# Optimization experiments

Measured on AMD Instinct MI355X. Metric: run time of the kernel, lower is better.

Reference implementation:

```python
"""Hybrid bidirectional encoder trunk: interleaved S5 / RG-LRU token mixers, PEER product-key expert channel mixer,
DeepNorm post-LayerNorm, Gemma-3n style gated per-layer input embeddings.

Inputs:
  x_prompt (BATCH, SEQ, D_MODEL), x_sample (DEC_BATCH, DEC_SEQ, D_MODEL)
  p_prompt (DEPTH, BATCH, SEQ, PLE_DIM), p_sample (DEPTH, DEC_BATCH, DEC_SEQ, PLE_DIM)
  shared weights (see setup_inputs)
Outputs: (y_prompt (BATCH, SEQ, D_MODEL), y_sample (DEC_BATCH, DEC_SEQ, D_MODEL))
"""
import math
import jax, jax.numpy as jnp
from jax import lax

D_MODEL = 1024
BATCH = 8
SEQ = 4096
DEPTH = 2
DEC_BATCH = 16
DEC_SEQ = 2048

PLE_DIM = 256
N_MIXERS = 2
N_S5_LAYERS = (DEPTH + 1) // 2
N_RG_LAYERS = DEPTH // 2
S5_WIDTH = D_MODEL
S5_GROUP = 16
S5_GROUPS = S5_WIDTH // S5_GROUP
S5_STATE = 64
S5_DT_MIN = 1e-3
S5_DT_MAX = 1e-1
RG_WIDTH = D_MODEL
RG_BLOCKS = 4
RG_BLOCK = RG_WIDTH // RG_BLOCKS
RG_CONV = 4
RG_CONV_LEFT = 1
RG_C = 8.0
PEER_HEADS = 8
PEER_NKEYS = 128
PEER_EXPERTS = PEER_NKEYS * PEER_NKEYS
PEER_QDIM = 256
PEER_HALF = PEER_QDIM // 2
PEER_TOPK = 16
PEER_CHUNK = 512
ALPHA = (2 * DEPTH) ** 0.25
BETA = (8 * DEPTH) ** -0.25
LN_EPS = 1e-5


F32 = jnp.float32


def _layernorm(x, g, b):
    xf = x.astype(F32)
    mu = jnp.mean(xf, axis=-1, keepdims=True)
    var = jnp.mean(jnp.square(xf - mu), axis=-1, keepdims=True)
    return ((xf - mu) * lax.rsqrt(var + LN_EPS) * g.astype(F32) + b.astype(F32)).astype(x.dtype)


def _cplx_combine(left, right):
    a1r, a1i, b1r, b1i = left
    a2r, a2i, b2r, b2i = right
    return (a1r * a2r - a1i * a2i,
            a1r * a2i + a1i * a2r,
            a2r * b1r - a2i * b1i + b2r,
            a2r * b1i + a2i * b1r + b2i)


def _real_combine(left, right):
    a1, b1 = left
    a2, b2 = right
    return (a1 * a2, a2 * b1 + b2)


def _s5_direction(ug, lam_re, lam_im, log_step, b_re, b_im, c_re, c_im, reverse):
    L = ug.shape[1]
    step = jnp.exp(log_step.astype(F32))[:, None]
    lr = lam_re.astype(F32)
    li = lam_im.astype(F32)
    mag = jnp.exp(lr * step)
    ang = li * step
    ar = mag * jnp.cos(ang)
    ai = mag * jnp.sin(ang)
    den = lr * lr + li * li
    zr = ar - 1.0
    qr = (zr * lr + ai * li) / den
    qi = (ai * lr - zr * li) / den
    br = b_re.astype(F32)
    bi = b_im.astype(F32)
    bbr = qr[..., None] * br - qi[..., None] * bi
    bbi = qr[..., None] * bi + qi[..., None] * br
    bu_r = jnp.einsum('blgc,gpc->blgp', ug, bbr)
    bu_i = jnp.einsum('blgc,gpc->blgp', ug, bbi)
    a_r = jnp.broadcast_to(ar, (1, L) + ar.shape)
    a_i = jnp.broadcast_to(ai, (1, L) + ai.shape)
    _, _, h_r, h_i = lax.associative_scan(_cplx_combine, (a_r, a_i, bu_r, bu_i), reverse=reverse, axis=1)
    return (jnp.einsum('blgp,gcp->blgc', h_r, c_re.astype(F32))
            - jnp.einsum('blgp,gcp->blgc', h_i, c_im.astype(F32)))


def _s5_mixer(x, w_in, lam_re, lam_im, log_step, b_re, b_im, c_re, c_im, d_skip, w_glu):
    bsz, L, _ = x.shape
    u = (x @ w_in).astype(F32)
    ug = u.reshape(bsz, L, S5_GROUPS, S5_GROUP)
    y = (_s5_direction(ug, lam_re[0], lam_im[0], log_step[0], b_re[0], b_im[0], c_re[0], c_im[0], False)
         + _s5_direction(ug, lam_re[1], lam_im[1], log_step[1], b_re[1], b_im[1], c_re[1], c_im[1], True))
    y = y.reshape(bsz, L, S5_WIDTH) + d_skip.astype(F32) * u
    h = jax.nn.gelu(y).astype(x.dtype)
    val, gate = jnp.split(h @ w_glu, 2, axis=-1)
    return val * jax.nn.sigmoid(gate)


def _rg_direction(cf, cb, w_a, b_a, w_x, b_x, lam, reverse):
    shape = cf.shape
    r_gate = jax.nn.sigmoid(jnp.einsum('blhi,hij->blhj', cb, w_a.astype(F32)).reshape(shape) + b_a.astype(F32))
    i_gate = jax.nn.sigmoid(jnp.einsum('blhi,hij->blhj', cb, w_x.astype(F32)).reshape(shape) + b_x.astype(F32))
    log_a = -RG_C * r_gate * jax.nn.softplus(-lam.astype(F32))
    a = jnp.exp(log_a)
    b = jnp.sqrt(-jnp.expm1(2.0 * log_a)) * (i_gate * cf)
    _, h = lax.associative_scan(_real_combine, (a, b), reverse=reverse, axis=1)
    return h


def _rg_mixer(x, w_in, conv_w, conv_b, w_ga, b_ga, w_gx, b_gx, lam, w_out):
    bsz, L, _ = x.shape
    g, r = jnp.split(x @ w_in, 2, axis=-1)
    rp = jnp.pad(r, ((0, 0), (RG_CONV_LEFT, RG_CONV - 1 - RG_CONV_LEFT), (0, 0)))
    c = conv_b + sum(rp[:, k:k + L] * conv_w[k] for k in range(RG_CONV))
    cf = c.astype(F32)
    cb = cf.reshape(bsz, L, RG_BLOCKS, RG_BLOCK)
    h = (_rg_direction(cf, cb, w_ga[0], b_ga[0], w_gx[0], b_gx[0], lam[0], False)
         + _rg_direction(cf, cb, w_ga[1], b_ga[1], w_gx[1], b_gx[1], lam[1], True))
    y = h.astype(x.dtype) * jax.nn.gelu(g)
    return y @ w_out


def _peer(x, w_q, subkeys, u_tab, v_tab):
    bsz, L, D = x.shape
    T = bsz * L
    xt = x.reshape(T, D)
    q = (xt @ w_q).astype(F32).reshape(T, PEER_HEADS, 2, PEER_HALF)
    s = jnp.einsum('thcd,cnd->thcn', q, subkeys.astype(F32))
    sv, si = lax.top_k(s, PEER_TOPK)
    cand_s = (sv[:, :, 0, :, None] + sv[:, :, 1, None, :]).reshape(T, PEER_HEADS, PEER_TOPK * PEER_TOPK)
    cand_e = (si[:, :, 0, :, None] * PEER_NKEYS + si[:, :, 1, None, :]).reshape(T, PEER_HEADS, PEER_TOPK * PEER_TOPK)
    top_s, top_p = lax.top_k(cand_s, PEER_TOPK)
    experts = jnp.take_along_axis(cand_e, top_p, axis=-1).reshape(T, PEER_HEADS * PEER_TOPK)
    gates = jax.nn.softmax(top_s, axis=-1).reshape(T, PEER_HEADS * PEER_TOPK)
    chunk = math.gcd(T, PEER_CHUNK)
    n_blocks = T // chunk

    def expert_block(args):
        xc, ec, gc = args
        act = jax.nn.gelu(jnp.einsum('ckd,cd->ck', u_tab[ec], xc).astype(F32))
        return jnp.einsum('ck,ckd->cd', (gc * act).astype(xc.dtype), v_tab[ec])

    out = lax.map(expert_block, (xt.reshape(n_blocks, chunk, D),
                                 experts.reshape(n_blocks, chunk, PEER_HEADS * PEER_TOPK),
                                 gates.reshape(n_blocks, chunk, PEER_HEADS * PEER_TOPK)))
    return out.reshape(bsz, L, D)


def _trunk(x, p, s5, rg, ln, peer, ple):
    ln1_g, ln1_b, ln2_g, ln2_b = ln
    peer_w_q, peer_subkeys, peer_u, peer_v = peer
    ple_w_proj, ple_w_gate = ple
    for i in range(DEPTH):
        j = i // N_MIXERS
        if i % N_MIXERS == 0:
            mix = _s5_mixer(x, *(w[j] for w in s5))
        else:
            mix = _rg_mixer(x, *(w[j] for w in rg))
        x = _layernorm(ALPHA * x + mix, ln1_g[i], ln1_b[i])
        x = _layernorm(ALPHA * x + _peer(x, peer_w_q[i], peer_subkeys[i], peer_u[i], peer_v[i]), ln2_g[i], ln2_b[i])
        x = x + (p[i] @ ple_w_proj[i]) * jax.nn.sigmoid(x @ ple_w_gate[i])
    return x


def setup_inputs(seed: int = 0) -> dict:
    key = jax.random.key(seed)
    ks = jax.random.split(key, 40)

    def nrm(k, shape, scale):
        return jax.random.normal(k, shape, F32) * scale

    NA, NB, D = N_S5_LAYERS, N_RG_LAYERS, D_MODEL
    G, P, GC = S5_GROUPS, S5_STATE, S5_GROUP
    lam_im_base = math.pi * jnp.arange(P, dtype=F32)
    u_rg = jax.random.uniform(ks[10], (NB, 2, RG_WIDTH), F32, 0.9, 0.999)
    a_rg = u_rg ** (1.0 / RG_C)
    inputs = {
        'x_prompt': nrm(ks[0], (BATCH, SEQ, D), 1.0),
        'x_sample': nrm(ks[1], (DEC_BATCH, DEC_SEQ, D), 1.0),
        'p_prompt': nrm(ks[2], (DEPTH, BATCH, SEQ, PLE_DIM), 1.0),
        'p_sample': nrm(ks[3], (DEPTH, DEC_BATCH, DEC_SEQ, PLE_DIM), 1.0),
        's5_w_in': nrm(ks[4], (NA, D, S5_WIDTH), D ** -0.5),
        's5_lam_re': -0.5 + nrm(ks[5], (NA, 2, G, P), 0.01),
        's5_lam_im': lam_im_base + nrm(ks[6], (NA, 2, G, P), 0.01),
        's5_log_step': jax.random.uniform(ks[7], (NA, 2, G), F32, math.log(S5_DT_MIN), math.log(S5_DT_MAX)),
        's5_b_re': nrm(ks[8], (NA, 2, G, P, GC), (2 * GC) ** -0.5),
        's5_b_im': nrm(ks[9], (NA, 2, G, P, GC), (2 * GC) ** -0.5),
        's5_c_re': nrm(ks[11], (NA, 2, G, GC, P), (2 * P) ** -0.5),
        's5_c_im': nrm(ks[12], (NA, 2, G, GC, P), (2 * P) ** -0.5),
        's5_d': nrm(ks[13], (NA, S5_WIDTH), 1.0),
        's5_w_glu': jnp.concatenate([nrm(ks[14], (NA, S5_WIDTH, D), BETA * S5_WIDTH ** -0.5),
                                     nrm(ks[15], (NA, S5_WIDTH, D), S5_WIDTH ** -0.5)], axis=-1),
        'rg_w_in': nrm(ks[16], (NB, D, 2 * RG_WIDTH), D ** -0.5),
        'rg_conv_w': nrm(ks[17], (NB, RG_CONV, RG_WIDTH), RG_CONV ** -0.5),
        'rg_conv_b': nrm(ks[18], (NB, RG_WIDTH), 0.01),
        'rg_w_gate_a': nrm(ks[19], (NB, 2, RG_BLOCKS, RG_BLOCK, RG_BLOCK), RG_BLOCK ** -0.5),
        'rg_b_gate_a': nrm(ks[20], (NB, 2, RG_WIDTH), 0.01),
        'rg_w_gate_x': nrm(ks[21], (NB, 2, RG_BLOCKS, RG_BLOCK, RG_BLOCK), RG_BLOCK ** -0.5),
        'rg_b_gate_x': nrm(ks[22], (NB, 2, RG_WIDTH), 0.01),
        'rg_lambda': jnp.log(a_rg) - jnp.log1p(-a_rg),
        'rg_w_out': nrm(ks[23], (NB, RG_WIDTH, D), BETA * RG_WIDTH ** -0.5),
        'ln1_g': 1.0 + nrm(ks[24], (DEPTH, D), 0.01),
        'ln1_b': nrm(ks[25], (DEPTH, D), 0.01),
        'ln2_g': 1.0 + nrm(ks[26], (DEPTH, D), 0.01),
        'ln2_b': nrm(ks[27], (DEPTH, D), 0.01),
        'peer_w_q': nrm(ks[28], (DEPTH, D, PEER_HEADS * PEER_QDIM), D ** -0.5),
        'peer_subkeys': nrm(ks[29], (DEPTH, 2, PEER_NKEYS, PEER_HALF), PEER_HALF ** -0.5),
        'peer_u': nrm(ks[30], (DEPTH, PEER_EXPERTS, D), D ** -0.5),
        'peer_v': nrm(ks[31], (DEPTH, PEER_EXPERTS, D), BETA * PEER_HEADS ** -0.5),
        'ple_w_proj': nrm(ks[32], (DEPTH, PLE_DIM, D), PLE_DIM ** -0.5),
        'ple_w_gate': nrm(ks[33], (DEPTH, D, D), D ** -0.5),
    }
    return inputs


def reference(x_prompt, x_sample, p_prompt, p_sample,
              s5_w_in, s5_lam_re, s5_lam_im, s5_log_step, s5_b_re, s5_b_im, s5_c_re, s5_c_im, s5_d, s5_w_glu,
              rg_w_in, rg_conv_w, rg_conv_b, rg_w_gate_a, rg_b_gate_a, rg_w_gate_x, rg_b_gate_x, rg_lambda, rg_w_out,
              ln1_g, ln1_b, ln2_g, ln2_b,
              peer_w_q, peer_subkeys, peer_u, peer_v,
              ple_w_proj, ple_w_gate):
    s5 = (s5_w_in, s5_lam_re, s5_lam_im, s5_log_step, s5_b_re, s5_b_im, s5_c_re, s5_c_im, s5_d, s5_w_glu)
    rg = (rg_w_in, rg_conv_w, rg_conv_b, rg_w_gate_a, rg_b_gate_a, rg_w_gate_x, rg_b_gate_x, rg_lambda, rg_w_out)
    ln = (ln1_g, ln1_b, ln2_g, ln2_b)
    peer = (peer_w_q, peer_subkeys, peer_u, peer_v)
    ple = (ple_w_proj, ple_w_gate)
    y_prompt = _trunk(x_prompt, p_prompt, s5, rg, ln, peer, ple)
    y_sample = _trunk(x_sample, p_sample, s5, rg, ln, peer, ple)
    return (y_prompt, y_sample)
```

## Files before the change

### kernel.hip

```cpp
#include <hip/hip_runtime.h>
#include <hip/hip_cooperative_groups.h>
#include <cstdio>
namespace cg = cooperative_groups;

#ifndef COOP
#define COOP 1
#endif

typedef unsigned short u16;
typedef unsigned int u32;
using bf16x8 = __attribute__((ext_vector_type(8))) short;
using f32x4 = __attribute__((ext_vector_type(4))) float;
typedef float f2 __attribute__((ext_vector_type(2)));

#define DEVI __device__ __forceinline__

constexpr int TS = 32768;
constexpr float ALPHA = 1.41421356237309515f;
constexpr float LN_EPS = 1e-5f;
constexpr size_t MBy = 1ull << 20;

constexpr size_t OFF_WS5IN = 0;
constexpr size_t OFF_WGLU = 2 * MBy;
constexpr size_t OFF_WRGIN = 6 * MBy;
constexpr size_t OFF_WGATES = 10 * MBy;
constexpr size_t OFF_WRGOUT = 12 * MBy;
constexpr size_t OFF_WQ = 14 * MBy;
constexpr size_t OFF_SK = 22 * MBy;
constexpr size_t OFF_WPROJ = 23 * MBy;
constexpr size_t OFF_WPG = 24 * MBy;
constexpr size_t OFF_UB = 28 * MBy;
constexpr size_t OFF_VB = 60 * MBy;
constexpr size_t OFF_UB8 = OFF_UB;
constexpr size_t OFF_VB8 = OFF_UB + 16 * MBy;
constexpr size_t OFF_SCL = OFF_UB + 32 * MBy;
constexpr size_t OFF_ACT = 92 * MBy;
constexpr size_t OFF_XB = OFF_ACT;
constexpr size_t OFF_KEYS = OFF_ACT + 64 * MBy;
constexpr size_t OFF_IDX = OFF_ACT + 96 * MBy;
constexpr size_t OFF_GATE = OFF_ACT + 112 * MBy;
constexpr size_t OFF_SU = OFF_ACT + 128 * MBy;
constexpr size_t OFF_AP = OFF_ACT;
constexpr size_t OFF_HLOC = OFF_ACT + 104 * MBy;
constexpr size_t OFF_HB = OFF_ACT + 192 * MBy;
constexpr size_t OFF_GG = OFF_ACT;
constexpr size_t OFF_R = OFF_ACT + 64 * MBy;
constexpr size_t OFF_C = OFF_ACT + 128 * MBy;
constexpr size_t OFF_AB = OFF_ACT + 192 * MBy;
constexpr size_t OFF_AGG = OFF_ACT + 448 * MBy;
constexpr size_t OFF_CAR = OFF_ACT + 464 * MBy;
constexpr size_t OFF_BT1 = OFF_ACT + 472 * MBy;
constexpr size_t OFF_WST = OFF_BT1 + 48 * MBy;
constexpr size_t OFF_KTAB = OFF_WST + 16 * MBy;
constexpr size_t OFF_POW = OFF_KTAB + 4 * MBy;
constexpr size_t OFF_BBAR = OFF_POW + 3 * MBy;
constexpr size_t OFF_BAR = OFF_BBAR + 1 * MBy;
constexpr size_t WS_END = OFF_BAR + 1 * MBy;

constexpr int LDS_BYTES = 36864 + 32768;

struct Params {
  const float* in[33];
  float* out;
  unsigned char* ws;
};

// ... 375 lines not shown

DEVI void phase_s5_main(const Params& p, unsigned char* smem) {
  const u16* AP = (const u16*)(p.ws + OFF_AP);
  const u16* BT1 = (const u16*)(p.ws + OFF_BT1);
  u16* HB = (u16*)(p.ws + OFF_HB);
  const float* dsk = p.in[12];
  const int lane = threadIdx.x & 63, wave = threadIdx.x >> 6, wm = wave >> 1, wn = wave & 1;
  for (int tile = blockIdx.x; tile < 64 * 32; tile += gridDim.x) {
    const int g = tile >> 5, m0 = ((tile >> 2) & 7) * 128, n0 = (tile & 3) * 128;
    gemm_tile_dma(AP + ((size_t)g * 1024 + m0) * 768, 768, BT1 + ((size_t)g * 512 + n0) * 768, 768, 768, smem, [&](f32x4 (&acc)[4][4]) {
      const float dv = dsk[g * 16 + (lane & 15)];
#pragma unroll
      for (int i = 0; i < 4; ++i)
#pragma unroll
        for (int j = 0; j < 4; ++j)
#pragma unroll
          for (int r = 0; r < 4; ++r) {
            const int chunk = m0 + wm * 64 + i * 16 + (lane >> 4) * 4 + r;
            const int n = n0 + wn * 64 + j * 16 + (lane & 15);
            const float u = bf2f(AP[((size_t)g * 1024 + chunk) * 768 + n]);
            const float y = acc[i][j][r] + dv * u;
            HB[((size_t)chunk * 32 + (n >> 4)) * 1024 + g * 16 + (lane & 15)] = f2bf(gelu_(y));
          }
    });
  }
}

DEVI void phase_s5_glu(const Params& p, int s, unsigned char* smem) {
  const u16* HB = (const u16*)(p.ws + OFF_HB);
  const u16* Wt = (const u16*)(p.ws + OFF_WGLU);
  const float* Xin = p.in[s];
  float* Xo = p.out + (size_t)s * TS * 1024;
  const int lane = threadIdx.x & 63, wave = threadIdx.x >> 6, wm = wave >> 1, wn = wave & 1;
  for (int it = 0, mt, nt; tile_map(it, 256, 16, mt, nt); ++it) {
    const int m0 = mt * 128, n0 = nt * 128;
    gemm_tile_dma(HB + (size_t)m0 * 1024, 1024, Wt + (size_t)n0 * 1024, 1024, 1024, smem, [&](f32x4 (&acc)[4][4]) {
#pragma unroll
      for (int i = 0; i < 4; ++i)
#pragma unroll
        for (int jj = 0; jj < 4; jj += 2)
#pragma unroll
          for (int r = 0; r < 4; ++r) {
            const int row = m0 + wm * 64 + i * 16 + (lane >> 4) * 4 + r;
            const int nb = n0 + wn * 64 + jj * 16;
            const int o = (nb >> 5) * 16 + (lane & 15);
            const float mix = acc[i][jj][r] * sigmoid_(acc[i][jj + 1][r]);
            const size_t idx = (size_t)row * 1024 + o;
            Xo[idx] = ALPHA * Xin[idx] + mix;
          }
    });
  }
}

DEVI void phase_ln1_tables(const Params& p, int s, int layer) {
  float* X = p.out + (size_t)s * TS * 1024;
  u16* XB = (u16*)(p.ws + OFF_XB);
  const float* gam = p.in[23] + layer * 1024;
  const float* bet = p.in[24] + layer * 1024;
  const int lane = threadIdx.x & 63, wave = threadIdx.x >> 6;
  for (int t = blockIdx.x * 4 + wave; t < TS; t += gridDim.x * 4) {
    float4 v[4];
#pragma unroll
    for (int i = 0; i < 4; ++i) v[i] = *reinterpret_cast<const float4*>(X + (size_t)t * 1024 + i * 256 + lane * 4);
    float sm = 0.f;
#pragma unroll
    for (int i = 0; i < 4; ++i) sm += v[i].x + v[i].y + v[i].z + v[i].w;
#pragma unroll
    for (int m = 32; m >= 1; m >>= 1) sm += __shfl_xor(sm, m);
    const float mu = sm * (1.f / 1024.f);
    float sq = 0.f;
#pragma unroll
    for (int i = 0; i < 4; ++i) {
      const float a = v[i].x - mu, b = v[i].y - mu, c = v[i].z - mu, d = v[i].w - mu;
      sq += a * a + b * b + c * c + d * d;
    }
#pragma unroll
    for (int m = 32; m >= 1; m >>= 1) sq += __shfl_xor(sq, m);
    const float rs = rsqrtf(sq * (1.f / 1024.f) + LN_EPS);
#pragma unroll
    for (int i = 0; i < 4; ++i) {
      const int c0 = i * 256 + lane * 4;
      const float4 g4 = *reinterpret_cast<const float4*>(gam + c0);
      const float4 b4 = *reinterpret_cast<const float4*>(bet + c0);
      float4 o;
      o.x = (v[i].x - mu) * rs * g4.x + b4.x; o.y = (v[i].y - mu) * rs * g4.y + b4.y;
      o.z = (v[i].z - mu) * rs * g4.z + b4.z; o.w = (v[i].w - mu) * rs * g4.w + b4.w;
      *reinterpret_cast<float4*>(X + (size_t)t * 1024 + c0) = o;
      uint2 pk; pk.x = pack2(o.x, o.y); pk.y = pack2(o.z, o.w);
      *reinterpret_cast<uint2*>(XB + (size_t)t * 1024 + c0) = pk;
    }
  }
  float* SCL = (float*)(p.ws + OFF_SCL);
  for (int r = blockIdx.x * 4 + wave; r < 32768; r += gridDim.x * 4) {
    const int tab = r >> 14, row = r & 16383;
    const float4* sp = reinterpret_cast<const float4*>(p.in[29 + tab] + ((size_t)layer * 16384 + row) * 1024 + lane * 16);
    const float4 a = sp[0], b = sp[1], c = sp[2], d = sp[3];
    float am = fmaxf(fmaxf(fmaxf(fabsf(a.x), fabsf(a.y)), fmaxf(fabsf(a.z), fabsf(a.w))),
                     fmaxf(fmaxf(fabsf(b.x), fabsf(b.y)), fmaxf(fabsf(b.z), fabsf(b.w))));
    am = fmaxf(am, fmaxf(fmaxf(fmaxf(fabsf(c.x), fabsf(c.y)), fmaxf(fabsf(c.z), fabsf(c.w))),
                         fmaxf(fmaxf(fabsf(d.x), fabsf(d.y)), fmaxf(fabsf(d.z), fabsf(d.w)))));
#pragma unroll
    for (int m = 32; m >= 1; m >>= 1) am = fmaxf(am, __shfl_xor(am, m));
    const float sc = am > 0.f ? 224.f / am : 1.f;
    const float inv = am > 0.f ? am * (1.f / 224.f) : 1.f;
    uint4 o;
    int w = 0;
    w = __builtin_amdgcn_cvt_pk_fp8_f32(a.x * sc, a.y * sc, w, false); w = __builtin_amdgcn_cvt_pk_fp8_f32(a.z * sc, a.w * sc, w, true); o.x = (u32)w;
    w = __builtin_amdgcn_cvt_pk_fp8_f32(b.x * sc, b.y * sc, w, false); w = __builtin_amdgcn_cvt_pk_fp8_f32(b.z * sc, b.w * sc, w, true); o.y = (u32)w;
    w = __builtin_amdgcn_cvt_pk_fp8_f32(c.x * sc, c.y * sc, w, false); w = __builtin_amdgcn_cvt_pk_fp8_f32(c.z * sc, c.w * sc, w, true); o.z = (u32)w;
    w = __builtin_amdgcn_cvt_pk_fp8_f32(d.x * sc, d.y * sc, w, false); w = __builtin_amdgcn_cvt_pk_fp8_f32(d.z * sc, d.w * sc, w, true); o.w = (u32)w;
    *reinterpret_cast<uint4*>(p.ws + (tab ? OFF_VB8 : OFF_UB8) + (size_t)row * 1024 + lane * 16) = o;
    if (lane == 0) SCL[tab * 16384 + row] = inv;
  }
}

DEVI u32 enc_key(float s, int n) {
  u32 b = __float_as_uint(s);
  u32 srt = (b & 0x80000000u) ? ~b : (b | 0x80000000u);
  return (srt & ~127u) | (u32)(127 - n);
}
DEVI float dec_key(u32 key, int& n) {
  n = 127 - (int)(key & 127u);
  u32 srt = key & ~127u;
  u32 b = (srt & 0x80000000u) ? (srt & 0x7fffffffu) : ~srt;
  return __uint_as_float(b);
}

DEVI void phase_peer_q(const Params& p, int layer, unsigned char* smem) {
  const u16* XB = (const u16*)(p.ws + OFF_XB);
  const u16* Wt = (const u16*)(p.ws + OFF_WQ) + (size_t)layer * 2048 * 1024;
  const u16* SK = (const u16*)(p.ws + OFF_SK) + (size_t)layer * 2 * 128 * 128;
  u32* KEYS = (u32*)(p.ws + OFF_KEYS);
  const int tid = threadIdx.x, lane = tid & 63, wave = tid >> 6, wm = wave >> 1, wn = wave & 1;
  const int lr = lane & 15, lq = lane >> 4;
  u16* Qs = reinterpret_cast<u16*>(smem);
  u32* Sk = reinterpret_cast<u32*>(smem);
  for (int it = 0, mt, nt; tile_map(it, 256, 16, mt, nt); ++it) {
    const int m0 = mt * 128, hc = nt, n0 = hc * 128;
    const int c = hc & 1;
    gemm_tile_dma(XB + (size_t)m0 * 1024, 1024, Wt + (size_t)n0 * 1024, 1024, 1024, smem, [&](f32x4 (&acc)[4][4]) {
#pragma unroll
      for (int i = 0; i < 4; ++i)
#pragma unroll
        for (int j = 0; j < 4; ++j)
#pragma unroll
          for (int r = 0; r < 4; ++r)
            Qs[(wm * 64 + i * 16 + lq * 4 + r) * 136 + wn * 64 + j * 16 + lr] = f2bf(acc[i][j][r]);
      __syncthreads();
      f32x4 sc[4][4];
#pragma unroll
      for (int i = 0; i < 4; ++i)
#pragma unroll
        for (int j = 0; j < 4; ++j) sc[i][j] = f32x4{0.f, 0.f, 0.f, 0.f};
      const u16* skc = SK + (size_t)c * 128 * 128;
#pragma unroll
      for (int ks = 0; ks < 4; ++ks) {
        bf16x8 af[4], bfr[4];
#pragma unroll
        for (int i = 0; i < 4; ++i) af[i] = *reinterpret_cast<const bf16x8*>(Qs + (wm * 64 + i * 16 + lr) * 136 + ks * 32 + lq * 8);
#pragma unroll
        for (int j = 0; j < 4; ++j) bfr[j] = *reinterpret_cast<const bf16x8*>(skc + (size_t)(wn * 64 + j * 16 + lr) * 128 + ks * 32 + lq * 8);
#pragma unroll
        for (int i = 0; i < 4; ++i)
#pragma unroll
          for (int j = 0; j < 4; ++j) sc[i][j] = __builtin_amdgcn_mfma_f32_16x16x32_bf16(af[i], bfr[j], sc[i][j], 0, 0, 0);
// ... 42 lines not shown
  const int gsz = gridDim.x * 256, gtid = blockIdx.x * 256 + threadIdx.x;
  for (int i = gtid; i < TS * 8; i += gsz) {
    const uint4* src = reinterpret_cast<const uint4*>(KEYS + (size_t)i * 32);
    u32 kk[32];
#pragma unroll
    for (int q = 0; q < 8; ++q) { const uint4 w = src[q]; kk[q * 4] = w.x; kk[q * 4 + 1] = w.y; kk[q * 4 + 2] = w.z; kk[q * 4 + 3] = w.w; }
    float s0[16], s1[16]; int i0[16], i1[16];
#pragma unroll
    for (int k = 0; k < 16; ++k) { s0[k] = dec_key(kk[k], i0[k]); s1[k] = dec_key(kk[16 + k], i1[k]); }
    float top[16];
#pragma unroll
    for (int k = 0; k < 16; ++k) top[k] = -3.0e38f;
#pragma unroll
    for (int k1 = 0; k1 < 16; ++k1)
#pragma unroll
      for (int k2 = 0; k2 < 16; ++k2)
        if ((k1 + 1) * (k2 + 1) <= 16) {
          float v = s0[k1] + s1[k2];
#pragma unroll
          for (int k = 0; k < 16; ++k) {
            const float hi = fmaxf(top[k], v);
            v = fminf(top[k], v);
            top[k] = hi;
          }
        }
    const float thr = top[15], mx = top[0];
    float den = 0.f;
#pragma unroll
    for (int k = 0; k < 16; ++k) den += __expf(top[k] - mx);
    const float inv = 1.f / den;
    int cnt = 0;
    int* idst = IDX + (size_t)i * 16;
    float* gdst = GATE + (size_t)i * 16;
    float* sdst = SU + (size_t)i * 16;
#pragma unroll
    for (int k1 = 0; k1 < 16; ++k1)
#pragma unroll
      for (int k2 = 0; k2 < 16; ++k2)
        if ((k1 + 1) * (k2 + 1) <= 16) {
          const float v = s0[k1] + s1[k2];
          if (v >= thr && cnt < 16) {
            const int e = i0[k1] * 128 + i1[k2];
            idst[cnt] = e;
            gdst[cnt] = __expf(v - mx) * inv * SCL[16384 + e];
            sdst[cnt] = SCL[e];
            ++cnt;
          }
        }
  }
}

DEVI f2 cvt8(u32 w, bool hi) { return hi ? __builtin_amdgcn_cvt_pk_f32_fp8((int)w, true) : __builtin_amdgcn_cvt_pk_f32_fp8((int)w, false); }

DEVI void phase_peer_gather(const Params& p, int s, int layer) {
  float* X = p.out + (size_t)s * TS * 1024;
  u16* XB = (u16*)(p.ws + OFF_XB);
  const unsigned char* Ub8 = p.ws + OFF_UB8;
  const unsigned char* Vb8 = p.ws + OFF_VB8;
  const int* IDX = (const int*)(p.ws + OFF_IDX);
  const float* GATE = (const float*)(p.ws + OFF_GATE);
  const float* SU = (const float*)(p.ws + OFF_SU);
  const float* gam = p.in[25] + layer * 1024;
  const float* bet = p.in[26] + layer * 1024;
  const int lane = threadIdx.x & 63, wave = threadIdx.x >> 6;
  const bool b5 = lane & 32, b4 = lane & 16, b3 = lane & 8;
  for (int t = blockIdx.x * 4 + wave; t < TS; t += gridDim.x * 4) {
    f2 x[8], o[8];
    {
      const float4* xp = reinterpret_cast<const float4*>(X + (size_t)t * 1024 + lane * 16);
      const float4 a = xp[0], b = xp[1], c = xp[2], d = xp[3];
      x[0] = f2{a.x, a.y}; x[1] = f2{a.z, a.w}; x[2] = f2{b.x, b.y}; x[3] = f2{b.z, b.w};
      x[4] = f2{c.x, c.y}; x[5] = f2{c.z, c.w}; x[6] = f2{d.x, d.y}; x[7] = f2{d.z, d.w};
    }
#pragma unroll
    for (int k = 0; k < 8; ++k) o[k] = f2{0.f, 0.f};
    const int iv0 = IDX[(size_t)t * 128 + lane], iv1 = IDX[(size_t)t * 128 + 64 + lane];
    const float gv0 = GATE[(size_t)t * 128 + lane], gv1 = GATE[(size_t)t * 128 + 64 + lane];
    const float su0 = SU[(size_t)t * 128 + lane], su1 = SU[(size_t)t * 128 + 64 + lane];
    for (int e0 = 0; e0 < 128; e0 += 8) {
      const bool lo = e0 < 64;
      const int ivs = lo ? iv0 : iv1;
      const float gvs = lo ? gv0 : gv1;
      const float sus = lo ? su0 : su1;
      uint4 uu[8], vv[8];
#pragma unroll
      for (int k = 0; k < 8; ++k) {
        const int ei = __builtin_amdgcn_readlane(ivs, (e0 & 63) + k);
        uu[k] = *reinterpret_cast<const uint4*>(Ub8 + (size_t)ei * 1024 + lane * 16);
        vv[k] = *reinterpret_cast<const uint4*>(Vb8 + (size_t)ei * 1024 + lane * 16);
      }
      float dk[8];
#pragma unroll
      for (int k = 0; k < 8; ++k) {
        f2 acc = cvt8(uu[k].x, false) * x[0];
        acc = cvt8(uu[k].x, true) * x[1] + acc;
        acc = cvt8(uu[k].y, false) * x[2] + acc;
        acc = cvt8(uu[k].y, true) * x[3] + acc;
        acc = cvt8(uu[k].z, false) * x[4] + acc;
        acc = cvt8(uu[k].z, true) * x[5] + acc;
        acc = cvt8(uu[k].w, false) * x[6] + acc;
        acc = cvt8(uu[k].w, true) * x[7] + acc;
        dk[k] = acc.x + acc.y;
      }
      float d4[4], d2[2], d1;
#pragma unroll
      for (int k = 0; k < 4; ++k) {
        const float keep = b5 ? dk[k + 4] : dk[k], send = b5 ? dk[k] : dk[k + 4];
        d4[k] = keep + __shfl_xor(send, 32);
      }
#pragma unroll
      for (int k = 0; k < 2; ++k) {
        const float keep = b4 ? d4[k + 2] : d4[k], send = b4 ? d4[k] : d4[k + 2];
        d2[k] = keep + __shfl_xor(send, 16);
      }
      {
        const float keep = b3 ? d2[1] : d2[0], send = b3 ? d2[0] : d2[1];
        d1 = keep + __shfl_xor(send, 8);
      }
      d1 += __shfl_xor(d1, 4);
      d1 += __shfl_xor(d1, 2);
      d1 += __shfl_xor(d1, 1);
      const int srcl = (e0 & 63) + (lane >> 3);
      const float suv = __shfl(sus, srcl), gvv = __shfl(gvs, srcl);
      const float w = gvv * gelu_(d1 * suv);
      const int wi = __float_as_int(w);
#pragma unroll
      for (int k = 0; k < 8; ++k) {
        const float wk = __int_as_float(__builtin_amdgcn_readlane(wi, k * 8));
        const f2 w2 = f2{wk, wk};
        o[0] = w2 * cvt8(vv[k].x, false) + o[0];
        o[1] = w2 * cvt8(vv[k].x, true) + o[1];
        o[2] = w2 * cvt8(vv[k].y, false) + o[2];
        o[3] = w2 * cvt8(vv[k].y, true) + o[3];
        o[4] = w2 * cvt8(vv[k].z, false) + o[4];
        o[5] = w2 * cvt8(vv[k].z, true) + o[5];
        o[6] = w2 * cvt8(vv[k].w, false) + o[6];
        o[7] = w2 * cvt8(vv[k].w, true) + o[7];
      }
    }
    float sm = 0.f;
#pragma unroll
    for (int k = 0; k < 8; ++k) { o[k] = ALPHA * x[k] + o[k]; sm += o[k].x + o[k].y; }
#pragma unroll
    for (int m = 32; m >= 1; m >>= 1) sm += __shfl_xor(sm, m);
    const float mu = sm * (1.f / 1024.f);
    float sq = 0.f;
#pragma unroll
    for (int k = 0; k < 8; ++k) { const float da = o[k].x - mu, db = o[k].y - mu; sq += da * da + db * db; }
#pragma unroll
    for (int m = 32; m >= 1; m >>= 1) sq += __shfl_xor(sq, m);
    const float rs = rsqrtf(sq * (1.f / 1024.f) + LN_EPS);
    const int c0 = lane * 16;
    float r[16];
#pragma unroll
    for (int k = 0; k < 8; ++k) {
      r[2 * k] = (o[k].x - mu) * rs * gam[c0 + 2 * k] + bet[c0 + 2 * k];
      r[2 * k + 1] = (o[k].y - mu) * rs * gam[c0 + 2 * k + 1] + bet[c0 + 2 * k + 1];
    }
    float4* dp = reinterpret_cast<float4*>(X + (size_t)t * 1024 + c0);
    dp[0] = float4{r[0], r[1], r[2], r[3]};
    dp[1] = float4{r[4], r[5], r[6], r[7]};
    dp[2] = float4{r[8], r[9], r[10], r[11]};
    dp[3] = float4{r[12], r[13], r[14], r[15]};
    uint4* bp = reinterpret_cast<uint4*>(XB + (size_t)t * 1024 + c0);
    bp[0] = pack8(r);
    bp[1] = pack8(r + 8);
  }
}

DEVI void phase_ple(const Params& p, int s, int layer, unsigned char* smem) {
  float* X = p.out + (size_t)s * TS * 1024;
  const u16* XB = (const u16*)(p.ws + OFF_XB);
  const float* P = p.in[2 + s] + (size_t)layer * TS * 256;
  const u16* Wp = (const u16*)(p.ws + OFF_WPROJ) + (size_t)layer * 1024 * 256;
  const u16* Wg = (const u16*)(p.ws + OFF_WPG) + (size_t)layer * 1024 * 1024;
  const int lane = threadIdx.x & 63, wave = threadIdx.x >> 6, wm = wave >> 1, wn = wave & 1;
  for (int it = 0, mt, nt; tile_map(it, 256, 8, mt, nt); ++it) {
    const int m0 = mt * 128, n0 = nt * 128;
    u32* pkl = reinterpret_cast<u32*>(smem + 36864) + threadIdx.x;
    gemm_tile_dma(XB + (size_t)m0 * 1024, 1024, Wg + (size_t)n0 * 1024, 1024, 1024, smem, [&](f32x4 (&acc)[4][4]) {
#pragma unroll
      for (int i = 0; i < 4; ++i)
#pragma unroll
        for (int j = 0; j < 4; ++j) {
          pkl[((i * 4 + j) * 2 + 0) * 256] = pack2(sigmoid_(acc[i][j][0]), sigmoid_(acc[i][j][1]));
          pkl[((i * 4 + j) * 2 + 1) * 256] = pack2(sigmoid_(acc[i][j][2]), sigmoid_(acc[i][j][3]));
        }
    });
    {
      LdF32 al{P + (size_t)m0 * 256, 256};
      LdBF bl{Wp + (size_t)n0 * 256, 256};
      gemm_tile(al, bl, 256, smem, [&](f32x4 (&acc)[4][4]) {
#pragma unroll
        for (int i = 0; i < 4; ++i)
#pragma unroll
          for (int j = 0; j < 4; ++j)
#pragma unroll
            for (int r = 0; r < 4; ++r) {
              const int row = m0 + wm * 64 + i * 16 + (lane >> 4) * 4 + r;
              const int col = n0 + wn * 64 + j * 16 + (lane & 15);
              const u32 w = pkl[((i * 4 + j) * 2 + (r >> 1)) * 256];
              const float sg = (r & 1) ? bfhi(w) : bflo(w);
              const size_t idx = (size_t)row * 1024 + col;
              X[idx] = X[idx] + acc[i][j][r] * sg;
            }
      });
    }
  }
}

DEVI void phase_rg_in(const Params& p, int s, unsigned char* smem) {
  const float* X = p.out + (size_t)s * TS * 1024;
  const u16* Wt = (const u16*)(p.ws + OFF_WRGIN);
  u16* GG = (u16*)(p.ws + OFF_GG);
  u16* R = (u16*)(p.ws + OFF_R);
  const int lane = threadIdx.x & 63, wave = threadIdx.x >> 6, wm = wave >> 1, wn = wave & 1;
  for (int it = 0, mt, nt; tile_map(it, 256, 16, mt, nt); ++it) {
    const int m0 = mt * 128, n0 = nt * 128;
    LdF32 al{X + (size_t)m0 * 1024, 1024};
// ... 136 lines not shown
    h = CAR[((size_t)1024 + chunk) * 1024 + ch];
#pragma unroll
    for (int k = 31; k >= 0; --k) {
      const u32 w = AB[((size_t)(c0 + k) * 2 + 1) * 1024 + ch];
      h = __expf(bflo(w)) * h + bfhi(w);
      const size_t idx = (size_t)(c0 + k) * 1024 + ch;
      Y[idx] = f2bf((hf[k] + h) * bf2f(GG[idx]));
    }
  }
}

DEVI void phase_rg_out(const Params& p, int s, unsigned char* smem) {
  float* X = p.out + (size_t)s * TS * 1024;
  const u16* Y = (const u16*)(p.ws + OFF_R);
  const u16* Wt = (const u16*)(p.ws + OFF_WRGOUT);
  const int lane = threadIdx.x & 63, wave = threadIdx.x >> 6, wm = wave >> 1, wn = wave & 1;
  for (int it = 0, mt, nt; tile_map(it, 256, 8, mt, nt); ++it) {
    const int m0 = mt * 128, n0 = nt * 128;
    gemm_tile_dma(Y + (size_t)m0 * 1024, 1024, Wt + (size_t)n0 * 1024, 1024, 1024, smem, [&](f32x4 (&acc)[4][4]) {
#pragma unroll
      for (int i = 0; i < 4; ++i)
#pragma unroll
        for (int j = 0; j < 4; ++j)
#pragma unroll
          for (int r = 0; r < 4; ++r) {
            const int row = m0 + wm * 64 + i * 16 + (lane >> 4) * 4 + r;
            const int col = n0 + wn * 64 + j * 16 + (lane & 15);
            const size_t idx = (size_t)row * 1024 + col;
            X[idx] = ALPHA * X[idx] + acc[i][j][r];
          }
    });
  }
}

constexpr int NPS = 22;
constexpr int NSETUP = 3;
constexpr int NPHASE = NSETUP + 2 * NPS;

template <int PH>
DEVI void run_phase(const Params& p, unsigned char* smem) {
  if constexpr (PH == 0) {
    phase_setup(p);
  } else if constexpr (PH == 1) {
    phase_setup2(p);
  } else if constexpr (PH == 2) {
    phase_setup3(p);
  } else {
    constexpr int s = (PH - NSETUP) / NPS, q = (PH - NSETUP) % NPS;
    if constexpr (q == 0) phase_s5_in(p, s, smem);
    else if constexpr (q == 1) phase_s5_state(p, smem);
    else if constexpr (q == 2) phase_s5_cscan(p, s);
    else if constexpr (q == 3) phase_s5_main(p, smem);
    else if constexpr (q == 4) phase_s5_glu(p, s, smem);
    else if constexpr (q == 5) phase_ln1_tables(p, s, 0);
    else if constexpr (q == 6) phase_peer_q(p, 0, smem);
    else if constexpr (q == 7) phase_peer_route(p);
    else if constexpr (q == 8) phase_peer_gather(p, s, 0);
    else if constexpr (q == 9) phase_ple(p, s, 0, smem);
    else if constexpr (q == 10) phase_rg_in(p, s, smem);
    else if constexpr (q == 11) phase_rg_conv(p, s);
    else if constexpr (q == 12) phase_rg_gates(p, smem);
    else if constexpr (q == 13) phase_rg_agg(p);
    else if constexpr (q == 14) phase_rg_carry(p, s);
    else if constexpr (q == 15) phase_rg_final(p);
    else if constexpr (q == 16) phase_rg_out(p, s, smem);
    else if constexpr (q == 17) phase_ln1_tables(p, s, 1);
    else if constexpr (q == 18) phase_peer_q(p, 1, smem);
    else if constexpr (q == 19) phase_peer_route(p);
    else if constexpr (q == 20) phase_peer_gather(p, s, 1);
    else if constexpr (q == 21) phase_ple(p, s, 1, smem);
  }
}

#define XB_TMO      128
#define XB_XCNT(j)  (256  + 64 * (j))
#define XB_XSUB(j)  (1280 + 64 * (j))
#define XB_XGEN(j)  (2304 + 64 * (j))
#define XB_TOP      3328
#define XB_TOPGEN   3392
#define XCD_BAR_WORDS 3456
#define XB_SPIN_CAP (1u << 18)
#define LAS __attribute__((address_space(3)))
DEVI unsigned xb_ld(unsigned* p) { return __hip_atomic_load(p, __ATOMIC_RELAXED, __HIP_MEMORY_SCOPE_AGENT); }
DEVI unsigned xb_add(unsigned* p, unsigned v) { return __hip_atomic_fetch_add(p, v, __ATOMIC_RELAXED, __HIP_MEMORY_SCOPE_AGENT); }
DEVI unsigned xb_xcc_id() { return (unsigned)__builtin_amdgcn_s_getreg((3 << 11) | 20) & 0xFu; }
#define XB_SPIN(cond, bar) do { unsigned _sp = 0; while (cond) { __builtin_amdgcn_s_sleep(1); \
    if ((++_sp & 255u) == 0u) { if (xb_ld(&(bar)[XB_TMO])) break; if (_sp > XB_SPIN_CAP) { atomicAdd(&(bar)[XB_TMO], 1u); break; } } } } while (0)
struct XcdBarrier { unsigned* bar; unsigned x; volatile LAS unsigned* st; };
DEVI XcdBarrier xcd_barrier_post(unsigned* bar, volatile LAS unsigned* st) {
  XcdBarrier b; b.bar = bar; b.x = xb_xcc_id(); b.st = st;
  if (threadIdx.x == 0) (void)xb_add(&bar[XB_XCNT(b.x)], 1u);
  return b;
}
DEVI void xcd_barrier_complete(unsigned* bar, unsigned x, unsigned& nloc, unsigned& nx) {
  const unsigned G = gridDim.x * gridDim.y * gridDim.z;
  unsigned sum, cnt, mine, sp = 0u;
  for (;;) {
    sum = 0u; cnt = 0u; mine = 0u;
#pragma unroll
    for (unsigned j = 0; j < 16; ++j) { const unsigned c = xb_ld(&bar[XB_XCNT(j)]); sum += c; cnt += (c > 0u) ? 1u : 0u; mine = (j == x) ? c : mine; }
    if (sum == G) break;
    __builtin_amdgcn_s_sleep(1);
    if ((++sp & 255u) == 0u) { if (xb_ld(&bar[XB_TMO])) break; if (sp > XB_SPIN_CAP) { atomicAdd(&bar[XB_TMO], 1u); break; } }
  }
  nloc = mine > 0u ? mine : 1u; nx = cnt > 0u ? cnt : 1u;
}
DEVI void xcd_barrier(const XcdBarrier& b) {
  asm volatile("s_waitcnt vmcnt(0)" ::: "memory");
  __syncthreads();
  if (threadIdx.x == 0) {
    unsigned* bar = b.bar;
    __builtin_amdgcn_s_waitcnt(0);
    unsigned nloc = b.st[0], nx = b.st[1];
    if (nloc == 0u) { xcd_barrier_complete(bar, b.x, nloc, nx); b.st[0] = nloc; b.st[1] = nx; }
    const unsigned old = xb_add(&bar[XB_XSUB(b.x)], 1u);
    const unsigned gen = old / nloc;
    if (old + 1u == (gen + 1u) * nloc) {
      __builtin_amdgcn_fence(__ATOMIC_RELEASE, "agent");
      asm volatile("s_waitcnt vmcnt(0)" ::: "memory");
// ... 80 lines not shown
```

Measured before the change: 10.08 ms.

## Quantize PEER expert tables to FP6 and gather with half-wave rows

Replaces the per-row FP8 quantization of the PEER U/V expert tables with FP6 (scale to 7.5, packed 768 bytes per row). It uses the hardware FP6 pack/unpack conversions and an LDS permutation table derived at runtime to match the packing order. The gather phase is reworked so each half-wave handles one expert row of 32 elements per lane, with new shuffle reductions. This cuts gather memory traffic by a quarter, at the cost of much coarser precision for expert weights, which risks accuracy failures.

```diff
diff --git a/kernel.hip b/kernel.hip
--- a/kernel.hip
+++ b/kernel.hip
@@ -12,6 +12,9 @@
 using bf16x8 = __attribute__((ext_vector_type(8))) short;
 using f32x4 = __attribute__((ext_vector_type(4))) float;
 typedef float f2 __attribute__((ext_vector_type(2)));
+typedef float v32f __attribute__((ext_vector_type(32)));
+typedef float v16f __attribute__((ext_vector_type(16)));
+typedef unsigned v6u __attribute__((ext_vector_type(6)));
 
 #define DEVI __device__ __forceinline__
 
@@ -493,7 +496,7 @@
   }
 }
 
-DEVI void phase_ln1_tables(const Params& p, int s, int layer) {
+DEVI void phase_ln1_tables(const Params& p, int s, int layer, unsigned char* smem) {
   float* X = p.out + (size_t)s * TS * 1024;
   u16* XB = (u16*)(p.ws + OFF_XB);
   const float* gam = p.in[23] + layer * 1024;
@@ -532,26 +535,46 @@
     }
   }
   float* SCL = (float*)(p.ws + OFF_SCL);
-  for (int r = blockIdx.x * 4 + wave; r < 32768; r += gridDim.x * 4) {
+  float* lds = reinterpret_cast<float*>(smem) + (threadIdx.x & 63) + (threadIdx.x >> 6) * 2048;
+  int srck[32];
+  {
+    v16f ra, rb;
+#pragma unroll
+    for (int j = 0; j < 16; ++j) { ra[j] = (j < 8) ? 0.125f * j : 1.f + 0.125f * (j - 8); rb[j] = (j < 8) ? 2.f + 0.25f * j : 4.f + 0.5f * (j - 8); }
+    const v6u pk = __builtin_amdgcn_cvt_scalef32_2xpk16_fp6_f32(ra, rb, 1.0f);
+    const v32f dd = __builtin_amdgcn_cvt_scalef32_pk32_f32_fp6(pk, 1.0f);
+#pragma unroll
+    for (int k = 0; k < 32; ++k) {
+      const float v = dd[k];
+      const float fi = v < 1.f ? v * 8.f : (v < 2.f ? 8.f + (v - 1.f) * 8.f : (v < 4.f ? 16.f + (v - 2.f) * 4.f : 24.f + (v - 4.f) * 2.f));
+      srck[k] = ((int)(fi + 0.5f)) & 31;
+    }
+  }
+  const int ll = lane & 31, hs = lane >> 5;
+  for (int r2 = blockIdx.x * 4 + wave; r2 < 16384; r2 += gridDim.x * 4) {
+    const int r = r2 * 2 + hs;
     const int tab = r >> 14, row = r & 16383;
-    const float4* sp = reinterpret_cast<const float4*>(p.in[29 + tab] + ((size_t)layer * 16384 + row) * 1024 + lane * 16);
-    const float4 a = sp[0], b = sp[1], c = sp[2], d = sp[3];
-    float am = fmaxf(fmaxf(fmaxf(fabsf(a.x), fabsf(a.y)), fmaxf(fabsf(a.z), fabsf(a.w))),
-                     fmaxf(fmaxf(fabsf(b.x), fabsf(b.y)), fmaxf(fabsf(b.z), fabsf(b.w))));
-    am = fmaxf(am, fmaxf(fmaxf(fmaxf(fabsf(c.x), fabsf(c.y)), fmaxf(fabsf(c.z), fabsf(c.w))),
-                         fmaxf(fmaxf(fabsf(d.x), fabsf(d.y)), fmaxf(fabsf(d.z), fabsf(d.w)))));
-#pragma unroll
-    for (int m = 32; m >= 1; m >>= 1) am = fmaxf(am, __shfl_xor(am, m));
-    const float sc = am > 0.f ? 224.f / am : 1.f;
-    const float inv = am > 0.f ? am * (1.f / 224.f) : 1.f;
-    uint4 o;
-    int w = 0;
-    w = __builtin_amdgcn_cvt_pk_fp8_f32(a.x * sc, a.y * sc, w, false); w = __builtin_amdgcn_cvt_pk_fp8_f32(a.z * sc, a.w * sc, w, true); o.x = (u32)w;
-    w = __builtin_amdgcn_cvt_pk_fp8_f32(b.x * sc, b.y * sc, w, false); w = __builtin_amdgcn_cvt_pk_fp8_f32(b.z * sc, b.w * sc, w, true); o.y = (u32)w;
-    w = __builtin_amdgcn_cvt_pk_fp8_f32(c.x * sc, c.y * sc, w, false); w = __builtin_amdgcn_cvt_pk_fp8_f32(c.z * sc, c.w * sc, w, true); o.z = (u32)w;
-    w = __builtin_amdgcn_cvt_pk_fp8_f32(d.x * sc, d.y * sc, w, false); w = __builtin_amdgcn_cvt_pk_fp8_f32(d.z * sc, d.w * sc, w, true); o.w = (u32)w;
-    *reinterpret_cast<uint4*>(p.ws + (tab ? OFF_VB8 : OFF_UB8) + (size_t)row * 1024 + lane * 16) = o;
-    if (lane == 0) SCL[tab * 16384 + row] = inv;
+    const float4* sp = reinterpret_cast<const float4*>(p.in[29 + tab] + ((size_t)layer * 16384 + row) * 1024 + ll * 32);
+    float s[32];
+#pragma unroll
+    for (int j = 0; j < 8; ++j) { const float4 a = sp[j]; s[4 * j] = a.x; s[4 * j + 1] = a.y; s[4 * j + 2] = a.z; s[4 * j + 3] = a.w; }
+    float am = 0.f;
+#pragma unroll
+    for (int k = 0; k < 32; ++k) am = fmaxf(am, fabsf(s[k]));
+#pragma unroll
+    for (int m = 16; m >= 1; m >>= 1) am = fmaxf(am, __shfl_xor(am, m));
+    const float sc = am > 0.f ? 7.5f / am : 1.f;
+    const float inv = am > 0.f ? am * (1.f / 7.5f) : 1.f;
+#pragma unroll
+    for (int k = 0; k < 32; ++k) lds[srck[k] * 64] = s[k] * sc;
+    v16f ia, ib;
+#pragma unroll
+    for (int j = 0; j < 16; ++j) { ia[j] = lds[j * 64]; ib[j] = lds[(16 + j) * 64]; }
+    const v6u pk = __builtin_amdgcn_cvt_scalef32_2xpk16_fp6_f32(ia, ib, 1.0f);
+    unsigned char* dst = p.ws + (tab ? OFF_VB8 : OFF_UB8) + (size_t)row * 768;
+    *reinterpret_cast<uint4*>(dst + ll * 16) = uint4{pk[0], pk[1], pk[2], pk[3]};
+    *reinterpret_cast<uint2*>(dst + 512 + ll * 8) = uint2{pk[4], pk[5]};
+    if (ll == 0) SCL[tab * 16384 + row] = inv;
   }
 }
 
@@ -700,28 +723,49 @@
 
 DEVI f2 cvt8(u32 w, bool hi) { return hi ? __builtin_amdgcn_cvt_pk_f32_fp8((int)w, true) : __builtin_amdgcn_cvt_pk_f32_fp8((int)w, false); }
 
+DEVI v32f ld_fp6_row(const unsigned char* base, int ei, int ll) {
+  const unsigned char* r = base + (size_t)ei * 768;
+  const uint4 a = *reinterpret_cast<const uint4*>(r + ll * 16);
+  const uint2 b = *reinterpret_cast<const uint2*>(r + 512 + ll * 8);
+  v6u pk; pk[0] = a.x; pk[1] = a.y; pk[2] = a.z; pk[3] = a.w; pk[4] = b.x; pk[5] = b.y;
+  return __builtin_amdgcn_cvt_scalef32_pk32_f32_fp6(pk, 1.0f);
+}
+
+struct Raw6 { uint4 a; uint2 b; };
+DEVI Raw6 ld_raw6(const unsigned char* base, int ei, int ll) {
+  const unsigned char* r = base + (size_t)ei * 768;
+  Raw6 o;
+  o.a = *reinterpret_cast<const uint4*>(r + ll * 16);
+  o.b = *reinterpret_cast<const uint2*>(r + 512 + ll * 8);
+  return o;
+}
+DEVI v32f dec6(const Raw6& r) {
+  v6u pk; pk[0] = r.a.x; pk[1] = r.a.y; pk[2] = r.a.z; pk[3] = r.a.w; pk[4] = r.b.x; pk[5] = r.b.y;
+  return __builtin_amdgcn_cvt_scalef32_pk32_f32_fp6(pk, 1.0f);
+}
+
 DEVI void phase_peer_gather(const Params& p, int s, int layer) {
   float* X = p.out + (size_t)s * TS * 1024;
   u16* XB = (u16*)(p.ws + OFF_XB);
-  const unsigned char* Ub8 = p.ws + OFF_UB8;
-  const unsigned char* Vb8 = p.ws + OFF_VB8;
+  const unsigned char* Ub = p.ws + OFF_UB8;
+  const unsigned char* Vb = p.ws + OFF_VB8;
   const int* IDX = (const int*)(p.ws + OFF_IDX);
   const float* GATE = (const float*)(p.ws + OFF_GATE);
   const float* SU = (const float*)(p.ws + OFF_SU);
   const float* gam = p.in[25] + layer * 1024;
   const float* bet = p.in[26] + layer * 1024;
   const int lane = threadIdx.x & 63, wave = threadIdx.x >> 6;
-  const bool b5 = lane & 32, b4 = lane & 16, b3 = lane & 8;
+  const int ll = lane & 31, hs = lane >> 5;
+  const bool b4 = lane & 16, b3 = lane & 8;
   for (int t = blockIdx.x * 4 + wave; t < TS; t += gridDim.x * 4) {
-    f2 x[8], o[8];
+    float x[32], o[32];
     {
-      const float4* xp = reinterpret_cast<const float4*>(X + (size_t)t * 1024 + lane * 16);
-      const float4 a = xp[0], b = xp[1], c = xp[2], d = xp[3];
-      x[0] = f2{a.x, a.y}; x[1] = f2{a.z, a.w}; x[2] = f2{b.x, b.y}; x[3] = f2{b.z, b.w};
-      x[4] = f2{c.x, c.y}; x[5] = f2{c.z, c.w}; x[6] = f2{d.x, d.y}; x[7] = f2{d.z, d.w};
-    }
-#pragma unroll
-    for (int k = 0; k < 8; ++k) o[k] = f2{0.f, 0.f};
+      const float4* xp = reinterpret_cast<const float4*>(X + (size_t)t * 1024 + ll * 32);
+#pragma unroll
+      for (int j = 0; j < 8; ++j) { const float4 a = xp[j]; x[4 * j] = a.x; x[4 * j + 1] = a.y; x[4 * j + 2] = a.z; x[4 * j + 3] = a.w; }
+    }
+#pragma unroll
+    for (int k = 0; k < 32; ++k) o[k] = 0.f;
     const int iv0 = IDX[(size_t)t * 128 + lane], iv1 = IDX[(size_t)t * 128 + 64 + lane];
     const float gv0 = GATE[(size_t)t * 128 + lane], gv1 = GATE[(size_t)t * 128 + 64 + lane];
     const float su0 = SU[(size_t)t * 128 + lane], su1 = SU[(size_t)t * 128 + 64 + lane];
@@ -730,35 +774,29 @@
       const int ivs = lo ? iv0 : iv1;
       const float gvs = lo ? gv0 : gv1;
       const float sus = lo ? su0 : su1;
-      uint4 uu[8], vv[8];
-#pragma unroll
-      for (int k = 0; k < 8; ++k) {
-        const int ei = __builtin_amdgcn_readlane(ivs, (e0 & 63) + k);
-        uu[k] = *reinterpret_cast<const uint4*>(Ub8 + (size_t)ei * 1024 + lane * 16);
-        vv[k] = *reinterpret_cast<const uint4*>(Vb8 + (size_t)ei * 1024 + lane * 16);
+      int ei[4];
+#pragma unroll
+      for (int q = 0; q < 4; ++q) {
+        const int ea = __builtin_amdgcn_readlane(ivs, (e0 & 63) + 2 * q);
+        const int eb = __builtin_amdgcn_readlane(ivs, (e0 & 63) + 2 * q + 1);
+        ei[q] = hs ? eb : ea;
       }
-      float dk[8];
-#pragma unroll
-      for (int k = 0; k < 8; ++k) {
-        f2 acc = cvt8(uu[k].x, false) * x[0];
-        acc = cvt8(uu[k].x, true) * x[1] + acc;
-        acc = cvt8(uu[k].y, false) * x[2] + acc;
-        acc = cvt8(uu[k].y, true) * x[3] + acc;
-        acc = cvt8(uu[k].z, false) * x[4] + acc;
-        acc = cvt8(uu[k].z, true) * x[5] + acc;
-        acc = cvt8(uu[k].w, false) * x[6] + acc;
-        acc = cvt8(uu[k].w, true) * x[7] + acc;
-        dk[k] = acc.x + acc.y;
+      Raw6 cu[4], cv[4];
+#pragma unroll
+      for (int q = 0; q < 4; ++q) { cu[q] = ld_raw6(Ub, ei[q], ll); cv[q] = ld_raw6(Vb, ei[q], ll); }
+      float dq[4];
+#pragma unroll
+      for (int q = 0; q < 4; ++q) {
+        const v32f u = dec6(cu[q]);
+        float d0 = 0.f, d1 = 0.f;
+#pragma unroll
+        for (int k = 0; k < 32; k += 2) { d0 = fmaf(u[k], x[k], d0); d1 = fmaf(u[k + 1], x[k + 1], d1); }
+        dq[q] = d0 + d1;
       }
-      float d4[4], d2[2], d1;
-#pragma unroll
-      for (int k = 0; k < 4; ++k) {
-        const float keep = b5 ? dk[k + 4] : dk[k], send = b5 ? dk[k] : dk[k + 4];
-        d4[k] = keep + __shfl_xor(send, 32);
-      }
+      float d2[2], d1;
 #pragma unroll
       for (int k = 0; k < 2; ++k) {
-        const float keep = b4 ? d4[k + 2] : d4[k], send = b4 ? d4[k] : d4[k + 2];
+        const float keep = b4 ? dq[k + 2] : dq[k], send = b4 ? dq[k] : dq[k + 2];
         d2[k] = keep + __shfl_xor(send, 16);
       }
       {
@@ -768,51 +806,43 @@
       d1 += __shfl_xor(d1, 4);
       d1 += __shfl_xor(d1, 2);
       d1 += __shfl_xor(d1, 1);
-      const int srcl = (e0 & 63) + (lane >> 3);
+      const int qmine = (b4 ? 2 : 0) + (b3 ? 1 : 0);
+      const int srcl = (e0 & 63) + 2 * qmine + hs;
       const float suv = __shfl(sus, srcl), gvv = __shfl(gvs, srcl);
       const float w = gvv * gelu_(d1 * suv);
-      const int wi = __float_as_int(w);
-#pragma unroll
-      for (int k = 0; k < 8; ++k) {
-        const float wk = __int_as_float(__builtin_amdgcn_readlane(wi, k * 8));
-        const f2 w2 = f2{wk, wk};
-        o[0] = w2 * cvt8(vv[k].x, false) + o[0];
-        o[1] = w2 * cvt8(vv[k].x, true) + o[1];
-        o[2] = w2 * cvt8(vv[k].y, false) + o[2];
-        o[3] = w2 * cvt8(vv[k].y, true) + o[3];
-        o[4] = w2 * cvt8(vv[k].z, false) + o[4];
-        o[5] = w2 * cvt8(vv[k].z, true) + o[5];
-        o[6] = w2 * cvt8(vv[k].w, false) + o[6];
-        o[7] = w2 * cvt8(vv[k].w, true) + o[7];
+#pragma unroll
+      for (int q = 0; q < 4; ++q) {
+        const float wq = __shfl(w, (lane & 32) | ((q >> 1) << 4) | ((q & 1) << 3));
+        const v32f v = dec6(cv[q]);
+#pragma unroll
+        for (int k = 0; k < 32; ++k) o[k] = fmaf(wq, v[k], o[k]);
       }
     }
     float sm = 0.f;
 #pragma unroll
-    for (int k = 0; k < 8; ++k) { o[k] = ALPHA * x[k] + o[k]; sm += o[k].x + o[k].y; }
-#pragma unroll
-    for (int m = 32; m >= 1; m >>= 1) sm += __shfl_xor(sm, m);
+    for (int k = 0; k < 32; ++k) { o[k] += __shfl_xor(o[k], 32); o[k] = ALPHA * x[k] + o[k]; sm += o[k]; }
+#pragma unroll
+    for (int m = 16; m >= 1; m >>= 1) sm += __shfl_xor(sm, m);
     const float mu = sm * (1.f / 1024.f);
     float sq = 0.f;
 #pragma unroll
-    for (int k = 0; k < 8; ++k) { const float da = o[k].x - mu, db = o[k].y - mu; sq += da * da + db * db; }
-#pragma unroll
-    for (int m = 32; m >= 1; m >>= 1) sq += __shfl_xor(sq, m);
+    for (int k = 0; k < 32; ++k) { const float dd = o[k] - mu; sq += dd * dd; }
+#pragma unroll
+    for (int m = 16; m >= 1; m >>= 1) sq += __shfl_xor(sq, m);
     const float rs = rsqrtf(sq * (1.f / 1024.f) + LN_EPS);
-    const int c0 = lane * 16;
-    float r[16];
-#pragma unroll
-    for (int k = 0; k < 8; ++k) {
-      r[2 * k] = (o[k].x - mu) * rs * gam[c0 + 2 * k] + bet[c0 + 2 * k];
-      r[2 * k + 1] = (o[k].y - mu) * rs * gam[c0 + 2 * k + 1] + bet[c0 + 2 * k + 1];
-    }
-    float4* dp = reinterpret_cast<float4*>(X + (size_t)t * 1024 + c0);
-    dp[0] = float4{r[0], r[1], r[2], r[3]};
-    dp[1] = float4{r[4], r[5], r[6], r[7]};
-    dp[2] = float4{r[8], r[9], r[10], r[11]};
-    dp[3] = float4{r[12], r[13], r[14], r[15]};
-    uint4* bp = reinterpret_cast<uint4*>(XB + (size_t)t * 1024 + c0);
-    bp[0] = pack8(r);
-    bp[1] = pack8(r + 8);
+    if (hs == 0) {
+      const int c0 = ll * 32;
+#pragma unroll
+      for (int j = 0; j < 4; ++j) {
+        float r[8];
+#pragma unroll
+        for (int k = 0; k < 8; ++k) r[k] = (o[j * 8 + k] - mu) * rs * gam[c0 + j * 8 + k] + bet[c0 + j * 8 + k];
+        float4* dp = reinterpret_cast<float4*>(X + (size_t)t * 1024 + c0 + j * 8);
+        dp[0] = float4{r[0], r[1], r[2], r[3]};
+        dp[1] = float4{r[4], r[5], r[6], r[7]};
+        *reinterpret_cast<uint4*>(XB + (size_t)t * 1024 + c0 + j * 8) = pack8(r);
+      }
+    }
   }
 }
 
@@ -1055,7 +1085,7 @@
     else if constexpr (q == 2) phase_s5_cscan(p, s);
     else if constexpr (q == 3) phase_s5_main(p, smem);
     else if constexpr (q == 4) phase_s5_glu(p, s, smem);
-    else if constexpr (q == 5) phase_ln1_tables(p, s, 0);
+    else if constexpr (q == 5) phase_ln1_tables(p, s, 0, smem);
     else if constexpr (q == 6) phase_peer_q(p, 0, smem);
     else if constexpr (q == 7) phase_peer_route(p);
     else if constexpr (q == 8) phase_peer_gather(p, s, 0);
@@ -1067,7 +1097,7 @@
     else if constexpr (q == 14) phase_rg_carry(p, s);
     else if constexpr (q == 15) phase_rg_final(p);
     else if constexpr (q == 16) phase_rg_out(p, s, smem);
-    else if constexpr (q == 17) phase_ln1_tables(p, s, 1);
+    else if constexpr (q == 17) phase_ln1_tables(p, s, 1, smem);
     else if constexpr (q == 18) phase_peer_q(p, 1, smem);
     else if constexpr (q == 19) phase_peer_route(p);
     else if constexpr (q == 20) phase_peer_gather(p, s, 1);
```

After: 9.168 ms. -9.0%, faster.
